# Optimization experiments

Measured on AMD Instinct MI355X. Metric: run time of the kernel, lower is better.

## Reference

```python
import jax, jax.numpy as jnp
from jax import lax
import numpy as np

D_MODEL = 1024
BATCH = 2
SEQ = 8192
DEPTH = 2

PLE_DIM = 256
RET_HEADS = 6
RET_HEAD_DIM = 64
RET_WIDTH = RET_HEADS * RET_HEAD_DIM
POOL_WINDOWS = (2, 4, 8, 16)
POOL_GROUPS = len(POOL_WINDOWS)
POOL_GROUP_DIM = 64
POOL_WIDTH = POOL_GROUPS * POOL_GROUP_DIM
MLSTM_HEADS = 4
MLSTM_HEAD_DIM = 96
MLSTM_WIDTH = MLSTM_HEADS * MLSTM_HEAD_DIM
MLSTM_CONV = 4
MIX_WIDTH = RET_WIDTH + POOL_WIDTH + MLSTM_WIDTH
IN_WIDTH = 4 * RET_WIDTH + POOL_WIDTH + 4 * MLSTM_WIDTH + 2 * MLSTM_HEADS
CHUNK = 128
D_FF = -(-8 * D_MODEL // (3 * 256)) * 256
ROPE_BASE = 10000.0
EPS = 1e-6


def rmsnorm(x, g):
    xf = x.astype(jnp.float32)
    y = xf * lax.rsqrt(jnp.mean(xf * xf, axis=-1, keepdims=True) + EPS)
    return (y * g.astype(jnp.float32)).astype(x.dtype)


def head_norm(h, g):
    b, s, nh, d = h.shape
    mu = jnp.mean(h, axis=-1, keepdims=True)
    hc = h - mu
    var = jnp.mean(hc * hc, axis=-1, keepdims=True)
    y = (hc * lax.rsqrt(var + EPS)).reshape(b, s, nh * d)
    return y * g.astype(jnp.float32)


def rope(x, pos):
    half = x.shape[-1] // 2
    inv = ROPE_BASE ** (-jnp.arange(half, dtype=jnp.float32) / half)
    ang = pos.astype(jnp.float32)[..., None] * inv
    cos = jnp.cos(ang)[:, :, None, :]
    sin = jnp.sin(ang)[:, :, None, :]
    x1, x2 = x[..., :half], x[..., half:]
    return jnp.concatenate([x1 * cos - x2 * sin, x1 * sin + x2 * cos], axis=-1)


def to_chunks(x):
    b, s, nh, d = x.shape
    return x.reshape(b, s // CHUNK, CHUNK, nh, d).transpose(0, 3, 1, 2, 4)


def from_chunks(y):
    b, nh, nc, c, d = y.shape
    return y.transpose(0, 2, 3, 1, 4).reshape(b, nc * c, nh, d)


def causal_conv(x, w, bias):
    k, c = w.shape
    y = lax.conv_general_dilated(
        x, w[:, None, :].astype(x.dtype), window_strides=(1,),
        padding=((k - 1, 0),), dimension_numbers=("NWC", "WIO", "NWC"),
        feature_group_count=c)
    return y + bias.astype(x.dtype)


def retention(q, k, v, g, pos, gn_gain):
    f32 = jnp.float32
    b, s, _ = q.shape
    nh, d = RET_HEADS, RET_HEAD_DIM
    qh = rope(q.reshape(b, s, nh, d).astype(f32), pos)
    kh = rope(k.reshape(b, s, nh, d).astype(f32), pos) * (d ** -0.5)
    vh = v.reshape(b, s, nh, d).astype(f32)
    log_gamma = jnp.log1p(-(2.0 ** (-5.0 - jnp.arange(nh, dtype=f32))))
    qc, kc, vc = to_chunks(qh), to_chunks(kh), to_chunks(vh)
    idx = jnp.arange(CHUNK, dtype=f32)
    rel = idx[:, None] - idx[None, :]
    decay = jnp.where(rel >= 0, jnp.exp(log_gamma[:, None, None] * jnp.maximum(rel, 0.0)), 0.0)
    scores = jnp.einsum('bhncd,bhnsd->bhncs', qc, kc) * decay[None, :, None]
    y_intra = jnp.einsum('bhncs,bhnse->bhnce', scores, vc)
    zeta = jnp.exp(log_gamma[:, None] * (CHUNK - 1 - idx))
    kv = jnp.einsum('bhncd,bhnce->bhnde', kc * zeta[None, :, None, :, None], vc)
    chunk_decay = jnp.exp(log_gamma * CHUNK)[None, :, None, None]

    def step(r, kv_n):
        return chunk_decay * r + kv_n, r

    _, r_prev = lax.scan(step, jnp.zeros((b, nh, d, d), f32), jnp.moveaxis(kv, 2, 0))
    r_prev = jnp.moveaxis(r_prev, 0, 2)
    xi = jnp.exp(log_gamma[:, None] * (idx + 1.0))
    y_cross = jnp.einsum('bhncd,bhnde->bhnce', qc, r_prev) * xi[None, :, None, :, None]
    y = head_norm(from_chunks(y_intra + y_cross), gn_gain)
    return (jax.nn.silu(g.astype(f32)) * y).astype(q.dtype)


def pool_mix(u, w_pool, pool_scale):
    f32 = jnp.float32
    b, s, _ = u.shape
    uf = u.astype(f32)
    csum = jnp.pad(lax.cumsum(uf, axis=1), ((0, 0), (1, 0), (0, 0)))
    t1 = jnp.arange(1, s + 1, dtype=f32)
    outs = []
    for gi, w in enumerate(POOL_WINDOWS):
        lo, hi = gi * POOL_GROUP_DIM, (gi + 1) * POOL_GROUP_DIM
        cs = csum[:, :, lo:hi]
        upper = cs[:, 1:]
        lower = jnp.pad(cs[:, :s + 1 - w], ((0, 0), (w - 1, 0), (0, 0)))
        count = jnp.minimum(t1, float(w))[None, :, None]
        outs.append((upper - lower) / count - uf[:, :, lo:hi])
    pooled = jnp.stack(outs, axis=2)
    mixed = jnp.einsum('bsgc,gcd->bsgd', pooled, w_pool.astype(f32)).reshape(b, s, POOL_WIDTH)
    return (mixed * pool_scale.astype(f32)).astype(u.dtype)


def mlstm(q, k, v, o, i_pre, f_pre, conv_w, conv_b, b_i, b_f, gn_gain):
    f32 = jnp.float32
    b, s, _ = q.shape
    nh, d = MLSTM_HEADS, MLSTM_HEAD_DIM
    qk = jax.nn.silu(causal_conv(jnp.concatenate([q, k], axis=-1).astype(f32), conv_w.astype(f32), conv_b))
    qh = qk[..., :MLSTM_WIDTH].reshape(b, s, nh, d) * (d ** -0.5)
    kh = qk[..., MLSTM_WIDTH:].reshape(b, s, nh, d)
    vh = v.reshape(b, s, nh, d).astype(f32)
    log_i = i_pre.astype(f32) + b_i.astype(f32)
    log_f = jax.nn.log_sigmoid(f_pre.astype(f32) + b_f.astype(f32))
    nc = s // CHUNK
    qc, kc, vc = to_chunks(qh), to_chunks(kh), to_chunks(vh)
    li = log_i.reshape(b, nc, CHUNK, nh).transpose(0, 3, 1, 2)
    lf = log_f.reshape(b, nc, CHUNK, nh).transpose(0, 3, 1, 2)
    bcum = lax.cumsum(lf, axis=3)
    b_last = bcum[..., -1]
    causal = jnp.tril(jnp.ones((CHUNK, CHUNK), dtype=bool))
    log_d = jnp.where(causal, bcum[..., :, None] - bcum[..., None, :] + li[..., None, :], -jnp.inf)
    log_w = b_last[..., None] - bcum + li
    a = jnp.max(log_w, axis=-1)
    kw = kc * jnp.exp(log_w - a[..., None])[..., None]
    kv_loc = jnp.einsum('bhncd,bhnce->bhnde', kw, vc)
    n_loc = jnp.sum(kw, axis=3)

    def step(carry, xs):
        c_st, n_st, m_st = carry
        kv_n, n_n, a_n, bl_n = xs
        m_new = jnp.maximum(bl_n + m_st, a_n)
        s_old = jnp.exp(bl_n + m_st - m_new)
        s_new = jnp.exp(a_n - m_new)
        c_new = s_old[..., None, None] * c_st + s_new[..., None, None] * kv_n
        n_new = s_old[..., None] * n_st + s_new[..., None] * n_n
        return (c_new, n_new, m_new), (c_st, n_st, m_st)

    init = (jnp.zeros((b, nh, d, d), f32), jnp.zeros((b, nh, d), f32), jnp.zeros((b, nh), f32))
    xs = (jnp.moveaxis(kv_loc, 2, 0), jnp.moveaxis(n_loc, 2, 0), jnp.moveaxis(a, 2, 0), jnp.moveaxis(b_last, 2, 0))
    _, (c_prev, n_prev, m_prev) = lax.scan(step, init, xs)
    c_prev = jnp.moveaxis(c_prev, 0, 2)
    n_prev = jnp.moveaxis(n_prev, 0, 2)
    m_prev = jnp.moveaxis(m_prev, 0, 2)
    log_inter = bcum + m_prev[..., None]
    m_row = jnp.maximum(log_inter, jnp.max(log_d, axis=-1))
    sc = jnp.einsum('bhncd,bhnsd->bhncs', qc, kc) * jnp.exp(log_d - m_row[..., None])
    inter = jnp.exp(log_inter - m_row)
    num = jnp.einsum('bhncs,bhnse->bhnce', sc, vc) + inter[..., None] * jnp.einsum('bhncd,bhnde->bhnce', qc, c_prev)
    den = jnp.sum(sc, axis=-1) + inter * jnp.einsum('bhncd,bhnd->bhnc', qc, n_prev)
    den = jnp.maximum(jnp.abs(den), jnp.exp(-m_row))
    h = head_norm(from_chunks(num / den[..., None]), gn_gain)
    return (jax.nn.sigmoid(o.astype(f32)) * h).astype(q.dtype)


def hybrid_layer(x, p_i, positions, norm_mix, w_in, ret_gn, pool_w, pool_scale,
                 conv_w, conv_b, b_igate, b_fgate, mlstm_gn, w_out, norm_ffn,
                 w_gate_up, w_down, norm_ple, w_ple_gate, w_ple_proj):
    h = rmsnorm(x, norm_mix)
    z = h @ w_in
    sizes = [RET_WIDTH] * 4 + [POOL_WIDTH] + [MLSTM_WIDTH] * 4 + [MLSTM_HEADS] * 2
    offs = np.cumsum(sizes)[:-1].tolist()
    (rq, rk, rv, rg, pu, mq, mk, mv, mo, mi, mf) = jnp.split(z, offs, axis=-1)
    y_ret = retention(rq, rk, rv, rg, positions, ret_gn)
    y_pool = pool_mix(pu, pool_w, pool_scale)
    y_ml = mlstm(mq, mk, mv, mo, mi, mf, conv_w, conv_b, b_igate, b_fgate, mlstm_gn)
    x = x + jnp.concatenate([y_ret, y_pool, y_ml], axis=-1) @ w_out
    h = rmsnorm(x, norm_ffn)
    gu = h @ w_gate_up
    x = x + (jax.nn.silu(gu[..., :D_FF]) * gu[..., D_FF:]) @ w_down
    hp = rmsnorm(x, norm_ple)
    x = x + jax.nn.sigmoid(hp @ w_ple_gate) * (p_i @ w_ple_proj)
    return x


def setup_inputs(seed: int = 0) -> dict:
    key = jax.random.key(seed)
    ks = jax.random.split(key, 24)
    f32 = jnp.float32

    def nrm(k, shape, scale):
        return jax.random.normal(k, shape, f32) * scale

    def gain(k, shape):
        return 1.0 + 0.05 * jax.random.normal(k, shape, f32)

    return {
        "x": nrm(ks[0], (BATCH, SEQ, D_MODEL), 1.0),
        "p": nrm(ks[1], (DEPTH, BATCH, SEQ, PLE_DIM), 1.0),
        "positions": jnp.broadcast_to(jnp.arange(SEQ, dtype=jnp.int32), (BATCH, SEQ)),
        "norm_mix": gain(ks[2], (DEPTH, D_MODEL)),
        "w_in": nrm(ks[3], (DEPTH, D_MODEL, IN_WIDTH), D_MODEL ** -0.5),
        "ret_gn": gain(ks[4], (DEPTH, RET_WIDTH)),
        "pool_w": nrm(ks[5], (DEPTH, POOL_GROUPS, POOL_GROUP_DIM, POOL_GROUP_DIM), POOL_GROUP_DIM ** -0.5),
        "pool_scale": gain(ks[6], (DEPTH, POOL_WIDTH)),
        "conv_w": nrm(ks[7], (DEPTH, MLSTM_CONV, 2 * MLSTM_WIDTH), MLSTM_CONV ** -0.5),
        "conv_b": nrm(ks[8], (DEPTH, 2 * MLSTM_WIDTH), 0.02),
        "b_igate": nrm(ks[9], (DEPTH, MLSTM_HEADS), 0.1),
        "b_fgate": jnp.broadcast_to(jnp.linspace(3.0, 6.0, MLSTM_HEADS, dtype=f32), (DEPTH, MLSTM_HEADS)) + nrm(ks[10], (DEPTH, MLSTM_HEADS), 0.1),
        "mlstm_gn": gain(ks[11], (DEPTH, MLSTM_WIDTH)),
        "w_out": nrm(ks[12], (DEPTH, MIX_WIDTH, D_MODEL), MIX_WIDTH ** -0.5),
        "norm_ffn": gain(ks[13], (DEPTH, D_MODEL)),
        "w_gate_up": nrm(ks[14], (DEPTH, D_MODEL, 2 * D_FF), D_MODEL ** -0.5),
        "w_down": nrm(ks[15], (DEPTH, D_FF, D_MODEL), D_FF ** -0.5),
        "norm_ple": gain(ks[16], (DEPTH, D_MODEL)),
        "w_ple_gate": nrm(ks[17], (DEPTH, D_MODEL, D_MODEL), D_MODEL ** -0.5),
        "w_ple_proj": nrm(ks[18], (DEPTH, PLE_DIM, D_MODEL), PLE_DIM ** -0.5),
        "norm_final": gain(ks[19], (D_MODEL,)),
    }


def reference(x, p, positions, norm_mix, w_in, ret_gn, pool_w, pool_scale,
              conv_w, conv_b, b_igate, b_fgate, mlstm_gn, w_out, norm_ffn,
              w_gate_up, w_down, norm_ple, w_ple_gate, w_ple_proj, norm_final):
    for i in range(DEPTH):
        x = hybrid_layer(x, p[i], positions, norm_mix[i], w_in[i], ret_gn[i],
                         pool_w[i], pool_scale[i], conv_w[i], conv_b[i],
                         b_igate[i], b_fgate[i], mlstm_gn[i], w_out[i],
                         norm_ffn[i], w_gate_up[i], w_down[i], norm_ple[i],
                         w_ple_gate[i], w_ple_proj[i])
    return rmsnorm(x, norm_final)
```

## Files before the change

### kernel.hip

```cpp
#ifndef N_LAUNCHES
#define N_LAUNCHES 1
#endif
#include <hip/hip_runtime.h>
#include <hip/hip_cooperative_groups.h>
#include <cstdio>
#include <cstdint>
namespace cg = cooperative_groups;

#define LAS __attribute__((address_space(3)))
typedef unsigned short bf16_t;
typedef short bf16x8 __attribute__((ext_vector_type(8)));
typedef float f32x4 __attribute__((ext_vector_type(4)));
typedef unsigned u32x4 __attribute__((ext_vector_type(4)));
typedef unsigned u32x2 __attribute__((ext_vector_type(2)));

constexpr int T = 16384, DM = 1024, SEQ = 8192, DEPTH = 2, DFF = 2816, INW = 3336, PLE = 256;
constexpr int ZS = 3584;
constexpr int ZQ = 0, ZK = 384, ZV = 768, ZG = 1152, ZYP = 1536, ZMO = 1792, ZMQ = 2176, ZMK = 2560, ZMV = 2944, ZPU = 3328;
constexpr int LDS_BYTES = 147456;
constexpr size_t WL = 29392896;
constexpr size_t O_WIN = 0, O_WOUT = 7340032, O_WGU = 9437184, O_WD = 20971520, O_WPG = 26738688, O_WPP = 28835840, O_WPT = 29360128;
constexpr size_t WS_XB0 = 58785792, WS_Z = 92340224, WS_PB = 209780736, WS_ST = 226557952, WS_GATES = 260112384, WS_SSQ0 = 260636672, WS_SSQ1 = 261685248, WS_SC = 262733824, WS_Z0 = 262739968, WS_BAR = 262752256, WS_END = 262768640;
constexpr size_t ST_ML_OFF = 12582912;
constexpr int ML_ST = 9312;
// ... 337 lines not shown
}

struct Ctx {
    const int* pos; const float *ret_gn, *conv_w, *conv_b, *b_i, *b_f, *ml_gn;
    bf16_t* Z; const float* gates; float* st_ret; float* st_ml; float* sA; float* sB; float* sM; const bf16_t* wpT; float* z0;
};

__device__ __forceinline__ void rope8(float posf, int p, float (&sn)[8], float (&cs)[8]) {
    const f32x4 f0 = *(const f32x4*)(INV_FREQ + 8 * p), f1 = *(const f32x4*)(INV_FREQ + 8 * p + 4);
    const float fr_[8] = {f0.x, f0.y, f0.z, f0.w, f1.x, f1.y, f1.z, f1.w};
#pragma unroll
    for (int i = 0; i < 8; ++i) { float rev = (posf * fr_[i]) * 0.15915494309189535f; rev = rev - floorf(rev); sn[i] = __builtin_amdgcn_sinf(rev); cs[i] = __builtin_amdgcn_cosf(rev); }
}

__device__ __forceinline__ void ret_item_A(LAS unsigned char* lds, const Ctx& X, int item, int tid) {
    asm volatile("" : "+v"(tid));
    const int lane = tid & 63, w = __builtin_amdgcn_readfirstlane(tid >> 6), fr = lane & 15, fq = lane >> 4;
    const int bh = item >> 6, n = item & 63, b = bh / 6, h = bh % 6, tok0 = b * SEQ + n * 128;
    const float l2g = l2gamma(h);
    LAS bf16_t* Kt = (LAS bf16_t*)lds; LAS bf16_t* Vt = Kt + 64 * 136;
    {
        const int c = tid >> 2, p = tid & 3, token = tok0 + c;
        const bf16_t* zr = X.Z + (size_t)token * ZS + h * 64;
        const u32x4 k1 = *(const u32x4*)(zr + ZK + 8 * p), k2 = *(const u32x4*)(zr + ZK + 32 + 8 * p);
        const u32x4 v1 = *(const u32x4*)(zr + ZV + 16 * p), v2 = *(const u32x4*)(zr + ZV + 16 * p + 8);
        float sn[8], cs[8]; rope8((float)X.pos[token], p, sn, cs);
        float a[8], bq[8], o1[8], o2[8]; unpack8(k1, a); unpack8(k2, bq);
        const float sc = 0.125f * exp2f((float)(127 - c) * l2g);
#pragma unroll
        for (int i = 0; i < 8; ++i) { o1[i] = (a[i] * cs[i] - bq[i] * sn[i]) * sc; o2[i] = (a[i] * sn[i] + bq[i] * cs[i]) * sc; }
        store_col8(Kt, 136, 8 * p, c, o1); store_col8(Kt, 136, 32 + 8 * p, c, o2);
        unpack8(v1, a); unpack8(v2, bq);
        store_col8(Vt, 136, 16 * p, c, a); store_col8(Vt, 136, 16 * p + 8, c, bq);
    }
    __syncthreads();
    float* dst = X.st_ret + (size_t)item * 4096;
#pragma unroll
    for (int i = 0; i < 2; ++i) { const int ti = 2 * w + i, mt = ti >> 2, nt = ti & 3; f32x4 acc = {0.f, 0.f, 0.f, 0.f};
#pragma unroll
        for (int ks = 0; ks < 4; ++ks) acc = mma_T(Vt, 136, mt * 16, Kt, 136, nt * 16, ks * 32, acc, fr, fq);
        *(f32x4*)(dst + (mt * 16 + fr) * 64 + nt * 16 + 4 * fq) = acc; }
    __syncthreads();
}

__device__ __forceinline__ void ml_gates(const Ctx& X, int tok0, int h, int lane, float& li0, float& li1, float& bc0, float& bc1, float& blast) {
    const float bi = X.b_i[h], bf = X.b_f[h];
    const float* g0 = X.gates + (size_t)(tok0 + 2 * lane) * 8;
    li0 = g0[h] + bi; li1 = g0[8 + h] + bi;
    const float x0 = g0[4 + h] + bf, x1 = g0[12 + h] + bf;
    const float lf0 = fminf(x0, 0.f) - log1pf(__expf(-fabsf(x0))), lf1 = fminf(x1, 0.f) - log1pf(__expf(-fabsf(x1)));
    const float s = wave_scan_sum(lf0 + lf1, lane);
    bc1 = s; bc0 = s - lf1; blast = __shfl(s, 63);
}
__device__ __forceinline__ void conv8(const bf16_t* zp, int tseq, const float* cw, const float* cb, float (&y)[8]) {
    const f32x4 b0 = *(const f32x4*)cb, b1 = *(const f32x4*)(cb + 4);
    y[0] = b0.x; y[1] = b0.y; y[2] = b0.z; y[3] = b0.w; y[4] = b1.x; y[5] = b1.y; y[6] = b1.z; y[7] = b1.w;
#pragma unroll
    for (int j = 0; j < 4; ++j) { const int dt = j - 3;
        if (tseq + dt >= 0) { const u32x4 raw = *(const u32x4*)(zp + (long)dt * ZS); float x[8]; unpack8(raw, x);
            const f32x4 w0 = *(const f32x4*)(cw + j * 768), w1 = *(const f32x4*)(cw + j * 768 + 4);
            y[0] += w0.x * x[0]; y[1] += w0.y * x[1]; y[2] += w0.z * x[2]; y[3] += w0.w * x[3]; y[4] += w1.x * x[4]; y[5] += w1.y * x[5]; y[6] += w1.z * x[6]; y[7] += w1.w * x[7]; } }
#pragma unroll
    for (int i = 0; i < 8; ++i) y[i] = y[i] * fsigmoid(y[i]);
}

__device__ __forceinline__ void ml_item_A(LAS unsigned char* lds, const Ctx& X, int item, int tid) {
    asm volatile("" : "+v"(tid));
    const int lane = tid & 63, w = __builtin_amdgcn_readfirstlane(tid >> 6), fr = lane & 15, fq = lane >> 4;
    const int bh = item >> 6, n = item & 63, b = bh >> 2, h = bh & 3, tok0 = b * SEQ + n * 128;
    LAS bf16_t* Kt = (LAS bf16_t*)lds; LAS bf16_t* Vt = Kt + 96 * 136; LAS float* wg = (LAS float*)(lds + 56576);
    if (w == 0) {
        float li0, li1, bc0, bc1, blast; ml_gates(X, tok0, h, lane, li0, li1, bc0, bc1, blast);
        const float lw0 = blast - bc0 + li0, lw1 = blast - bc1 + li1, a = wave_max(fmaxf(lw0, lw1));
        wg[2 * lane] = __expf(lw0 - a); wg[2 * lane + 1] = __expf(lw1 - a);
        if (lane == 0) { X.sA[item] = a; X.sB[item] = blast; }
    }
    __syncthreads();
#pragma unroll
    for (int i = 0; i < 3; ++i) { const int pair = tid + 512 * i, part = pair % 12, c = pair / 12, token = tok0 + c, ch = h * 96 + 8 * part;
        float y[8]; conv8(X.Z + (size_t)token * ZS + ZMK + ch, n * 128 + c, X.conv_w + 384 + ch, X.conv_b + 384 + ch, y);
        const float g = wg[c];
#pragma unroll
        for (int k = 0; k < 8; ++k) y[k] *= g;
        store_col8(Kt, 136, 8 * part, c, y);
        const u32x4 v = *(const u32x4*)(X.Z + (size_t)token * ZS + ZMV + ch); unpack8(v, y);
        store_col8(Vt, 136, 8 * part, c, y); }
    for (int i = tid; i < 16 * 128; i += 512) { const int r = i >> 7, c = i & 127; Vt[(96 + r) * 136 + c] = (bf16_t)(r == 0 ? 0x3f80u : 0u); }
    __syncthreads();
    float* dst = X.st_ml + (size_t)item * ML_ST;
#pragma unroll 1
    for (int ti = w; ti < 42; ti += 8) { const int mt = ti / 6, nt = ti % 6; f32x4 acc = {0.f, 0.f, 0.f, 0.f};
#pragma unroll
        for (int ks = 0; ks < 4; ++ks) acc = mma_T(Vt, 136, mt * 16, Kt, 136, nt * 16, ks * 32, acc, fr, fq);
        const int e = mt * 16 + fr;
        if (e < 97) *(f32x4*)(dst + e * 96 + nt * 16 + 4 * fq) = acc; }
    __syncthreads();
}

__device__ __forceinline__ void pool_item(LAS unsigned char* lds, const Ctx& X, int ci, int tid) {
    asm volatile("" : "+v"(tid));
    const int lane = tid & 63, w = __builtin_amdgcn_readfirstlane(tid >> 6), fr = lane & 15, fq = lane >> 4;
    const int tok0 = ci * 128, n = ci & 63;
    LAS bf16_t* Us = (LAS bf16_t*)lds; LAS bf16_t* Ws = (LAS bf16_t*)(lds + 76032); LAS bf16_t* Pl = (LAS bf16_t*)(lds + 112896);
    for (int i = tid; i < 143 * 32; i += 512) { const int r = i >> 5, cch = i & 31; const int tseq = n * 128 - 15 + r;
        u32x4 v = {0u, 0u, 0u, 0u}; if (tseq >= 0) v = *(const u32x4*)(X.Z + (size_t)(tok0 - 15 + r) * ZS + ZPU + 8 * cch);
        *(LAS u32x4*)(Us + r * 264 + 8 * cch) = v; }
    for (int i = tid; i < 2048; i += 512) { const int r = i >> 3, cch = i & 7; *(LAS u32x4*)(Ws + r * 72 + 8 * cch) = *(const u32x4*)(X.wpT + r * 64 + 8 * cch); }
    __syncthreads();
#pragma unroll 1
    for (int g = 0; g < 4; ++g) { const int win = 2 << g;
#pragma unroll 1
        for (int i = 0; i < 2; ++i) { const int task = tid + 512 * i, oct = task & 7, c = task >> 3; float s[8] = {0.f, 0.f, 0.f, 0.f, 0.f, 0.f, 0.f, 0.f}, x[8];
            const LAS bf16_t* up = Us + (15 + c) * 264 + g * 64 + 8 * oct;
            for (int j = 0; j < win; ++j) { unpack8(*(const LAS u32x4*)(up - j * 264), x);
#pragma unroll
                for (int k = 0; k < 8; ++k) s[k] += x[k]; }
            unpack8(*(const LAS u32x4*)up, x);
            const float inv = 1.f / fminf((float)(n * 128 + c + 1), (float)win);
#pragma unroll
            for (int k = 0; k < 8; ++k) s[k] = s[k] * inv - x[k];
            *(LAS u32x4*)(Pl + c * 72 + 8 * oct) = pack8f(s); }
        __syncthreads();
        f32x4 acc[4];
#pragma unroll
        for (int nt = 0; nt < 4; ++nt) { acc[nt] = (f32x4){0.f, 0.f, 0.f, 0.f};
#pragma unroll
            for (int ks = 0; ks < 2; ++ks) acc[nt] = mma_T(Pl, 72, 16 * w, Ws + g * 64 * 72, 72, 16 * nt, 32 * ks, acc[nt], fr, fq); }
        bf16_t* zo = X.Z + (size_t)(tok0 + 16 * w + fr) * ZS + ZYP + g * 64 + 4 * fq;
#pragma unroll
        for (int nt = 0; nt < 4; ++nt) { u32x2 o; o.x = cvt_pk_bf16(acc[nt].x, acc[nt].y); o.y = cvt_pk_bf16(acc[nt].z, acc[nt].w); *(u32x2*)(zo + 16 * nt) = o; }
        __syncthreads(); }
}


__device__ __forceinline__ void t0_item(LAS unsigned char* lds, const Ctx& X, int grp, const bool xf32, const float* x0, const float* x1, const bf16_t* xb0, const bf16_t* xb1, const float* win, const float* gmix, const float* ssq, int tid) {
    asm volatile("" : "+v"(tid));
    const int lane = tid & 63, w = __builtin_amdgcn_readfirstlane(tid >> 6), ksub = lane >> 5, cl = lane & 31;
    const int col = grp * 32 + cl, src_col = col < 768 ? col : 1792 + (col - 768);
    LAS float* red = (LAS float*)lds;
    float a0 = 0.f, a1 = 0.f;
    const float* wp = win + (size_t)(128 * w + ksub) * INW + src_col;
#pragma unroll 8
    for (int i = 0; i < 64; ++i) { const int k = 128 * w + 2 * i + ksub; const float wv = wp[(size_t)(2 * i) * INW] * gmix[k];
        float xa, xc; if (xf32) { xa = x0[k]; xc = x1[k]; } else { xa = bflo((unsigned)xb0[k]); xc = bflo((unsigned)xb1[k]); } a0 += xa * wv; a1 += xc * wv; }
    red[((w * 2 + ksub) * 2 + 0) * 32 + cl] = a0; red[((w * 2 + ksub) * 2 + 1) * 32 + cl] = a1;
    __syncthreads();
    if (tid < 64) { const int bb = tid >> 5; float s = 0.f;
#pragma unroll
        for (int j = 0; j < 16; ++j) s += red[(j * 2 + bb) * 32 + cl];
        X.z0[bb * 1536 + col] = s * row_rs(ssq, bb * SEQ); }
    __syncthreads();
}

__device__ __forceinline__ void scan_phase(const Ctx& X, int gtid, int nthreads) {
    asm volatile("" : "+v"(gtid));
    for (int idx = gtid; idx < 49152 + 8 * ML_ST; idx += nthreads) {
        if (idx < 49152) {
            const int bh = idx >> 12, el = idx & 4095, h = bh % 6; const float cd = exp2f(128.f * l2gamma(h));
            float* p = X.st_ret + (size_t)bh * 64 * 4096 + el; float st = 0.f;
#pragma unroll 1
            for (int n0 = 0; n0 < 64; n0 += 32) { float kv[32];
#pragma unroll
                for (int j = 0; j < 32; ++j) kv[j] = p[(size_t)(n0 + j) * 4096];
#pragma unroll
                for (int j = 0; j < 32; ++j) { p[(size_t)(n0 + j) * 4096] = st; st = cd * st + kv[j]; } }
        } else {
            const int j0 = idx - 49152, bh = j0 / ML_ST, el = j0 % ML_ST;
            float* p = X.st_ml + (size_t)bh * 64 * ML_ST + el; float st = 0.f, m = 0.f;
#pragma unroll 1
            for (int n0 = 0; n0 < 64; n0 += 32) { float kv[32];
#pragma unroll
                for (int j = 0; j < 32; ++j) kv[j] = p[(size_t)(n0 + j) * ML_ST];
#pragma unroll
                for (int j = 0; j < 32; ++j) { const int item = bh * 64 + n0 + j; const float a = X.sA[item], bl = X.sB[item];
                    p[(size_t)(n0 + j) * ML_ST] = st; if (el == 0) X.sM[item] = m;
                    const float mn = fmaxf(bl + m, a), so = __expf(bl + m - mn), sw = __expf(a - mn);
                    st = so * st + sw * kv[j]; m = mn; } }
        }
    }
}

__device__ __forceinline__ void ret_item_C(LAS unsigned char* lds, const Ctx& X, int item, int tid) {
    asm volatile("" : "+v"(tid));
    const int lane = tid & 63, w = __builtin_amdgcn_readfirstlane(tid >> 6), fr = lane & 15, fq = lane >> 4;
    const int bh = item >> 6, n = item & 63, b = bh / 6, h = bh % 6, tok0 = b * SEQ + n * 128;
    const float l2g = l2gamma(h);
    LAS bf16_t* Qs = (LAS bf16_t*)lds; LAS bf16_t* Ks = Qs + 128 * 72; LAS bf16_t* Vt = Ks + 128 * 72; LAS bf16_t* Ps = Vt + 64 * 136; LAS bf16_t* Rt = Ps + 128 * 136;
    bf16_t* gp = X.Z + (size_t)(tok0 + 16 * w + fr) * ZS + ZG + h * 64 + 4 * fq;
    u32x2 gpre[4];
#pragma unroll
    for (int nt = 0; nt < 4; ++nt) gpre[nt] = *(const u32x2*)(gp + 16 * nt);
    {
        const int c = tid >> 2, p = tid & 3, token = tok0 + c;
        const bf16_t* zr = X.Z + (size_t)token * ZS + h * 64;
        const u32x4 q1 = *(const u32x4*)(zr + ZQ + 8 * p), q2 = *(const u32x4*)(zr + ZQ + 32 + 8 * p);
        const u32x4 k1 = *(const u32x4*)(zr + ZK + 8 * p), k2 = *(const u32x4*)(zr + ZK + 32 + 8 * p);
        const u32x4 v1 = *(const u32x4*)(zr + ZV + 16 * p), v2 = *(const u32x4*)(zr + ZV + 16 * p + 8);
        const float* rsrc = X.st_ret + (size_t)item * 4096 + (tid >> 3) * 64 + (tid & 7) * 8;
        const f32x4 r0 = *(const f32x4*)rsrc, r1 = *(const f32x4*)(rsrc + 4);
        float sn[8], cs[8]; rope8((float)X.pos[token], p, sn, cs);
        float a[8], bq[8], o1[8], o2[8];
        unpack8(q1, a); unpack8(q2, bq);
#pragma unroll
        for (int i = 0; i < 8; ++i) { o1[i] = a[i] * cs[i] - bq[i] * sn[i]; o2[i] = a[i] * sn[i] + bq[i] * cs[i]; }
        *(LAS u32x4*)(Qs + c * 72 + 8 * p) = pack8f(o1); *(LAS u32x4*)(Qs + c * 72 + 32 + 8 * p) = pack8f(o2);
        unpack8(k1, a); unpack8(k2, bq);
#pragma unroll
        for (int i = 0; i < 8; ++i) { o1[i] = (a[i] * cs[i] - bq[i] * sn[i]) * 0.125f; o2[i] = (a[i] * sn[i] + bq[i] * cs[i]) * 0.125f; }
        *(LAS u32x4*)(Ks + c * 72 + 8 * p) = pack8f(o1); *(LAS u32x4*)(Ks + c * 72 + 32 + 8 * p) = pack8f(o2);
        unpack8(v1, a); unpack8(v2, bq);
        store_col8(Vt, 136, 16 * p, c, a); store_col8(Vt, 136, 16 * p + 8, c, bq);
        *(LAS u32x4*)(Rt + (tid >> 3) * 72 + (tid & 7) * 8) = pack8(r0, r1);
    }
    __syncthreads();
    const int nks = (w >> 1) + 1;
    const int crow = 16 * w + fr;
#pragma unroll
    for (int nt = 0; nt < 8; ++nt) {
        if (nt < 2 * nks) {
            f32x4 s = {0.f, 0.f, 0.f, 0.f};
            if (nt <= w) {
#pragma unroll
                for (int ks = 0; ks < 2; ++ks) s = mma_T(Qs, 72, 16 * w, Ks, 72, 16 * nt, 32 * ks, s, fr, fq);
                const int s0 = 16 * nt + 4 * fq; float pv[4] = {s.x, s.y, s.z, s.w};
#pragma unroll
                for (int j = 0; j < 4; ++j) { const int d = crow - (s0 + j); pv[j] = d >= 0 ? pv[j] * exp2f((float)d * l2g) : 0.f; }
                if (n == 0 && w == 0 && nt == 0) {
                    const float* zq = X.z0 + b * 1536 + h * 64 + lane;
                    const float p00 = wave_sum(zq[0] * zq[384]) * 0.125f;
                    if (lane == 0) pv[0] = p00; }
                s = (f32x4){pv[0], pv[1], pv[2], pv[3]};
            }
            u32x2 o; o.x = cvt_pk_bf16(s.x, s.y); o.y = cvt_pk_bf16(s.z, s.w);
            *(LAS u32x2*)(Ps + crow * 136 + 16 * nt + 4 * fq) = o;
        }
    }
    __syncthreads();
    f32x4 y[4];
    const float xi = exp2f((float)(crow + 1) * l2g);
#pragma unroll
    for (int nt = 0; nt < 4; ++nt) { y[nt] = (f32x4){0.f, 0.f, 0.f, 0.f};
#pragma unroll
        for (int ks = 0; ks < 2; ++ks) y[nt] = mma_T(Qs, 72, 16 * w, Rt, 72, 16 * nt, 32 * ks, y[nt], fr, fq);
        y[nt] = y[nt] * xi; }
#pragma unroll
    for (int ks = 0; ks < 4; ++ks) if (ks < nks) {
#pragma unroll
        for (int nt = 0; nt < 4; ++nt) y[nt] = mma_T(Ps, 136, 16 * w, Vt, 136, 16 * nt, 32 * ks, y[nt], fr, fq); }
    float sum = 0.f;
#pragma unroll
    for (int nt = 0; nt < 4; ++nt) sum += (y[nt].x + y[nt].y) + (y[nt].z + y[nt].w);
    sum += __shfl_xor(sum, 16); sum += __shfl_xor(sum, 32);
    const float mu = sum * (1.f / 64.f); float var = 0.f;
#pragma unroll
    for (int nt = 0; nt < 4; ++nt) { y[nt] = y[nt] - mu; var += sumsq4(y[nt]); }
    var += __shfl_xor(var, 16); var += __shfl_xor(var, 32);
    const float rstd = rsqrtf(var * (1.f / 64.f) + 1e-6f);
    const float* gn = X.ret_gn + h * 64 + 4 * fq;
#pragma unroll
    for (int nt = 0; nt < 4; ++nt) { const u32x2 gw = gpre[nt]; const f32x4 gg = *(const f32x4*)(gn + 16 * nt);
        const float g0 = bflo(gw.x), g1 = bfhi(gw.x), g2 = bflo(gw.y), g3 = bfhi(gw.y);
        const f32x4 o = y[nt] * rstd * gg;
        u32x2 ov; ov.x = cvt_pk_bf16(g0 * fsigmoid(g0) * o.x, g1 * fsigmoid(g1) * o.y); ov.y = cvt_pk_bf16(g2 * fsigmoid(g2) * o.z, g3 * fsigmoid(g3) * o.w);
        *(u32x2*)(gp + 16 * nt) = ov; }
    __syncthreads();
}

__device__ __forceinline__ void ml_item_C(LAS unsigned char* lds, const Ctx& X, int item, int tid) {
    asm volatile("" : "+v"(tid));
    const int lane = tid & 63, w = __builtin_amdgcn_readfirstlane(tid >> 6), fr = lane & 15, fq = lane >> 4;
    const int bh = item >> 6, n = item & 63, b = bh >> 2, h = bh & 3, tok0 = b * SEQ + n * 128;
    LAS bf16_t* Qs = (LAS bf16_t*)lds; LAS bf16_t* Ks = Qs + 128 * 104; LAS bf16_t* Vt = Ks + 128 * 104; LAS bf16_t* Ps = Vt + 112 * 136; LAS bf16_t* Ct = Ps + 128 * 136;
    LAS float* uS = (LAS float*)(lds + 141824); LAS float* MS = uS + 128; LAS float* inS = MS + 128; LAS float* emS = inS + 128;
    bf16_t* op = X.Z + (size_t)(tok0 + 16 * w + fr) * ZS + ZMO + h * 96 + 4 * fq;
    u32x2 opre[6];
#pragma unroll
    for (int nt = 0; nt < 6; ++nt) opre[nt] = *(const u32x2*)(op + 16 * nt);
    if (w == 0) {
        float li0, li1, bc0, bc1, blast; ml_gates(X, tok0, h, lane, li0, li1, bc0, bc1, blast);
        const float mprev = X.sM[item];
        const float u0 = li0 - bc0, u1 = li1 - bc1;
        const float incl = wave_scan_max(fmaxf(u0, u1), lane);
        float excl = __shfl_up(incl, 1); if (lane == 0) excl = -INFINITY;
        const float gm0 = fmaxf(excl, u0), gm1 = fmaxf(gm0, u1);
        const float M0 = fmaxf(mprev, gm0), M1 = fmaxf(mprev, gm1);
        uS[2 * lane] = u0; uS[2 * lane + 1] = u1; MS[2 * lane] = M0; MS[2 * lane + 1] = M1;
        inS[2 * lane] = __expf(mprev - M0); inS[2 * lane + 1] = __expf(mprev - M1);
        emS[2 * lane] = __expf(-(bc0 + M0)); emS[2 * lane + 1] = __expf(-(bc1 + M1));
    }
#pragma unroll
    for (int i = 0; i < 3; ++i) { const int pair = tid + 512 * i, part = pair % 12, c = pair / 12, token = tok0 + c, ch = h * 96 + 8 * part;
        float y[8]; conv8(X.Z + (size_t)token * ZS + ZMQ + ch, n * 128 + c, X.conv_w + ch, X.conv_b + ch, y);
#pragma unroll
        for (int k = 0; k < 8; ++k) y[k] *= 0.10206207261596577f;
        *(LAS u32x4*)(Qs + c * 104 + 8 * part) = pack8f(y);
        conv8(X.Z + (size_t)token * ZS + ZMK + ch, n * 128 + c, X.conv_w + 384 + ch, X.conv_b + 384 + ch, y);
        *(LAS u32x4*)(Ks + c * 104 + 8 * part) = pack8f(y);
        const u32x4 v = *(const u32x4*)(X.Z + (size_t)token * ZS + ZMV + ch); unpack8(v, y);
        store_col8(Vt, 136, 8 * part, c, y); }
    for (int i = tid; i < 16 * 128; i += 512) { const int r = i >> 7, c = i & 127; Vt[(96 + r) * 136 + c] = (bf16_t)(r == 0 ? 0x3f80u : 0u); }
    { const float* src = X.st_ml + (size_t)item * ML_ST;
      for (int i = tid; i < 97 * 12; i += 512) { const int e = i / 12, c8 = i % 12; const f32x4 a = *(const f32x4*)(src + e * 96 + 8 * c8), bq = *(const f32x4*)(src + e * 96 + 8 * c8 + 4);
          *(LAS u32x4*)(Ct + e * 104 + 8 * c8) = pack8(a, bq); }
      for (int i = tid; i < 15 * 12; i += 512) { const int e = 97 + i / 12, c8 = i % 12; *(LAS u32x4*)(Ct + e * 104 + 8 * c8) = (u32x4){0u, 0u, 0u, 0u}; } }
    __syncthreads();
    const int nks = (w >> 1) + 1;
    const int crow = 16 * w + fr;
    const float Mc = MS[crow];
#pragma unroll
    for (int nt = 0; nt < 8; ++nt) {
        if (nt < 2 * nks) {
            f32x4 s = {0.f, 0.f, 0.f, 0.f};
            if (nt <= w) {
#pragma unroll
                for (int ks = 0; ks < 3; ++ks) s = mma_T(Qs, 104, 16 * w, Ks, 104, 16 * nt, 32 * ks, s, fr, fq);
                const int s0 = 16 * nt + 4 * fq; float pv[4] = {s.x, s.y, s.z, s.w};
                const f32x4 us = *(const LAS f32x4*)(uS + s0); const float uu[4] = {us.x, us.y, us.z, us.w};
#pragma unroll
                for (int j = 0; j < 4; ++j) pv[j] = (s0 + j <= crow) ? pv[j] * __expf(uu[j] - Mc) : 0.f;
                if (n == 0 && w == 0 && nt == 0) {
                    const float* zq = X.z0 + b * 1536 + 768 + h * 96; const float* cwq = X.conv_w + 3 * 768 + h * 96; const float* cbq = X.conv_b + h * 96;
                    float part = 0.f;
#pragma unroll
                    for (int rep = 0; rep < 2; ++rep) { const int d = lane + 64 * rep;
                        if (d < 96) { float qv = cbq[d] + cwq[d] * zq[d], kv = cbq[384 + d] + cwq[384 + d] * zq[384 + d];
                            qv = qv * fsigmoid(qv) * 0.10206207261596577f; kv = kv * fsigmoid(kv); part += qv * kv; } }
                    const float s00 = wave_sum(part) * __expf(uS[0] - MS[0]);
                    if (lane == 0) pv[0] = s00; }
                s = (f32x4){pv[0], pv[1], pv[2], pv[3]};
            }
            u32x2 o; o.x = cvt_pk_bf16(s.x, s.y); o.y = cvt_pk_bf16(s.z, s.w);
            *(LAS u32x2*)(Ps + crow * 136 + 16 * nt + 4 * fq) = o;
        }
    }
    __syncthreads();
    f32x4 y[7];
    const float inter = inS[crow];
#pragma unroll
    for (int nt = 0; nt < 7; ++nt) { y[nt] = (f32x4){0.f, 0.f, 0.f, 0.f};
#pragma unroll
        for (int ks = 0; ks < 3; ++ks) y[nt] = mma_T(Qs, 104, 16 * w, Ct, 104, 16 * nt, 32 * ks, y[nt], fr, fq);
        y[nt] = y[nt] * inter; }
#pragma unroll
    for (int ks = 0; ks < 4; ++ks) if (ks < nks) {
#pragma unroll
        for (int nt = 0; nt < 7; ++nt) y[nt] = mma_T(Ps, 136, 16 * w, Vt, 136, 16 * nt, 32 * ks, y[nt], fr, fq); }
    const float den_raw = __shfl(y[6].x, fr);
    const float rden = 1.f / fmaxf(fabsf(den_raw), emS[crow]);
    float sum = 0.f;
#pragma unroll
    for (int nt = 0; nt < 6; ++nt) { y[nt] = y[nt] * rden; sum += (y[nt].x + y[nt].y) + (y[nt].z + y[nt].w); }
    sum += __shfl_xor(sum, 16); sum += __shfl_xor(sum, 32);
    const float mu = sum * (1.f / 96.f); float var = 0.f;
#pragma unroll
    for (int nt = 0; nt < 6; ++nt) { y[nt] = y[nt] - mu; var += sumsq4(y[nt]); }
    var += __shfl_xor(var, 16); var += __shfl_xor(var, 32);
    const float rstd = rsqrtf(var * (1.f / 96.f) + 1e-6f);
    const float* gn = X.ml_gn + h * 96 + 4 * fq;
#pragma unroll
    for (int nt = 0; nt < 6; ++nt) { const u32x2 ow = opre[nt]; const f32x4 gg = *(const f32x4*)(gn + 16 * nt);
        const f32x4 o = y[nt] * rstd * gg;
        u32x2 ov; ov.x = cvt_pk_bf16(fsigmoid(bflo(ow.x)) * o.x, fsigmoid(bfhi(ow.x)) * o.y); ov.y = cvt_pk_bf16(fsigmoid(bflo(ow.y)) * o.z, fsigmoid(bfhi(ow.y)) * o.w);
        *(u32x2*)(op + 16 * nt) = ov; }
    __syncthreads();
}

__device__ __forceinline__ void transpose_item(const float* W, int ldw, int src0, int nvalid, const float* gain, bf16_t* Bt, int K, int r0, int k0, LAS float* scr, int lane) {
    const int c4 = (lane & 15) * 4, kq = lane >> 4;
    f32x4 v[16];
#pragma unroll
    for (int i = 0; i < 16; ++i) { const int kk = 4 * i + kq; v[i] = (f32x4){0.f, 0.f, 0.f, 0.f};
        if (c4 < nvalid) v[i] = *(const f32x4*)(W + (size_t)(k0 + kk) * ldw + src0 + c4);
        if (gain) v[i] = v[i] * gain[k0 + kk]; }
#pragma unroll
    for (int i = 0; i < 16; ++i) { LAS float* d = scr + (4 * i + kq) * 65 + c4; d[0] = v[i].x; d[1] = v[i].y; d[2] = v[i].z; d[3] = v[i].w; }
    asm volatile("s_waitcnt lgkmcnt(0)" ::: "memory");
    const int c = lane & 7;
#pragma unroll
    for (int j = 0; j < 8; ++j) { const int nn = (lane >> 3) + 8 * j; const LAS float* s = scr + (8 * c) * 65 + nn;
        u32x4 o; o.x = cvt_pk_bf16(s[0 * 65], s[1 * 65]); o.y = cvt_pk_bf16(s[2 * 65], s[3 * 65]); o.z = cvt_pk_bf16(s[4 * 65], s[5 * 65]); o.w = cvt_pk_bf16(s[6 * 65], s[7 * 65]);
        *(u32x4*)(Bt + (size_t)(r0 + nn) * K + k0 + 8 * c) = o; }
    asm volatile("s_waitcnt lgkmcnt(0)" ::: "memory");
}

struct Params { const float* in[21]; float* out; unsigned char* ws; int ph_lo, ph_hi; };
template <class Tp> __device__ __forceinline__ Tp* launder(Tp* p) { asm volatile("" : "+s"(p)); return p; }
typedef const __attribute__((address_space(4))) Params* KArgs;
__device__ __forceinline__ KArgs kargs() { KArgs p = (KArgs)__builtin_amdgcn_kernarg_segment_ptr(); asm volatile("" : "+s"(p)); return p; }

__device__ __forceinline__ void convert_weights(const int l, const int i0, const int i1, const int gw, const int NGW, LAS float* scr, const int lane) {
    KArgs P = kargs(); unsigned char* wl = P->ws + (size_t)l * WL;
    for (int it = i0 + gw; it < i1; it += NGW) {
        int r = it;
        if (r < 896) { const int nb = r % 56, kb = r / 56, r0 = nb * 64;
            const int src0 = r0 < 1536 ? r0 : r0 < 1920 ? r0 + 1408 : r0 < 3072 ? r0 - 128 : r0 < 3328 ? r0 - 1536 : r0;
            const int nvalid = r0 < 3328 ? 64 : (r0 == 3328 ? 8 : 0);
            transpose_item(P->in[4] + (size_t)l * DM * INW, INW, src0 < INW ? src0 : 0, nvalid, P->in[3] + l * DM, (bf16_t*)(wl + O_WIN), DM, r0, kb * 64, scr, lane); continue; }
        r -= 896;
        if (r < 256) { const int nb = r % 16, kb = r / 16; transpose_item(P->in[13] + (size_t)l * DM * DM, DM, nb * 64, 64, nullptr, (bf16_t*)(wl + O_WOUT), DM, nb * 64, kb * 64, scr, lane); continue; }
        r -= 256;
        if (r < 1408) { const int nb = r % 88, kb = r / 88, r0 = nb * 64, tile = r0 >> 8, cc0 = r0 & 255, j0 = 128 * tile + (cc0 & 127), src0 = cc0 < 128 ? j0 : DFF + j0;
            transpose_item(P->in[15] + (size_t)l * DM * 2 * DFF, 2 * DFF, src0, 64, P->in[14] + l * DM, (bf16_t*)(wl + O_WGU), DM, r0, kb * 64, scr, lane); continue; }
        r -= 1408;
        if (r < 704) { const int nb = r % 16, kb = r / 16; transpose_item(P->in[16] + (size_t)l * DFF * DM, DM, nb * 64, 64, nullptr, (bf16_t*)(wl + O_WD), DFF, nb * 64, kb * 64, scr, lane); continue; }
        r -= 704;
        if (r < 256) { const int nb = r % 16, kb = r / 16; transpose_item(P->in[18] + (size_t)l * DM * DM, DM, nb * 64, 64, P->in[17] + l * DM, (bf16_t*)(wl + O_WPG), DM, nb * 64, kb * 64, scr, lane); continue; }
        r -= 256;
        { const int nb = r % 16, kb = r / 16; transpose_item(P->in[19] + (size_t)l * PLE * DM, DM, nb * 64, 64, nullptr, (bf16_t*)(wl + O_WPP), PLE, nb * 64, kb * 64, scr, lane); }
    }
}

__device__ __forceinline__ void convert_p(const int l, const int gw, const int NGW, const int lane) {
    KArgs P = kargs(); const float* src = P->in[1] + (size_t)l * T * PLE; bf16_t* dst = (bf16_t*)(P->ws + WS_PB) + (size_t)l * T * PLE;
    for (int m0 = 4 * gw; m0 < T * PLE / 1024; m0 += 4 * NGW) {
        f32x4 v[4][4];
#pragma unroll
        for (int r = 0; r < 4; ++r) { const f32x4* xr = (const f32x4*)(src + (size_t)(m0 + r) * 1024) + lane;
#pragma unroll
            for (int j = 0; j < 4; ++j) v[r][j] = xr[64 * j]; }
#pragma unroll
        for (int r = 0; r < 4; ++r) { u32x2* o = (u32x2*)(dst + (size_t)(m0 + r) * 1024) + lane;
#pragma unroll
            for (int j = 0; j < 4; ++j) { u32x2 w; w.x = cvt_pk_bf16(v[r][j].x, v[r][j].y); w.y = cvt_pk_bf16(v[r][j].z, v[r][j].w); o[64 * j] = w; } }
    }
}

__device__ __forceinline__ Ctx make_ctx(int l) {
    KArgs P = kargs(); unsigned char* ws = P->ws;
    Ctx X;
    X.pos = (const int*)P->in[2]; X.ret_gn = P->in[5] + l * 384; X.conv_w = P->in[8] + l * 3072; X.conv_b = P->in[9] + l * 768; X.b_i = P->in[10] + l * 4; X.b_f = P->in[11] + l * 4; X.ml_gn = P->in[12] + l * 384;
    X.Z = (bf16_t*)(ws + WS_Z); X.gates = (const float*)(ws + WS_GATES); X.st_ret = (float*)(ws + WS_ST); X.st_ml = (float*)(ws + WS_ST + ST_ML_OFF);
    X.sA = (float*)(ws + WS_SC); X.sB = X.sA + 512; X.sM = X.sA + 1024; X.z0 = (float*)(ws + WS_Z0); X.wpT = (const bf16_t*)(ws + (size_t)l * WL + O_WPT);
    return X;
}

__device__ __forceinline__ void run_layer(const int l, LAS unsigned char* lds, const XcdBarrier& xbar, const int G, const int ph_lo, const int ph_hi) {
    int tid = threadIdx.x; const int pb = 1 + 8 * l;
        if (IN_PH(pb + 0)) {
        { KArgs P = kargs(); unsigned char* ws = P->ws;
          pg8::Gemm g{(const bf16_t*)(ws + WS_XB0), (const bf16_t*)(ws + (size_t)l * WL + O_WIN), T, 3584, DM, DM, (const float*)(ws + WS_SSQ0)}; pg8::StaticOrder S; S.init(T, 3584, G, (int)blockIdx.x);
          EpiZ E{(bf16_t*)(ws + WS_Z), (float*)(ws + WS_GATES), (const float*)(ws + WS_SSQ0)}; pg8::gemm_phase<EpiZ, true>(lds, g, S, E);
          if (2 * (S.nwg % G) == G) {
              if ((int)blockIdx.x >= S.nwg % G) {
                  int t_ = threadIdx.x; asm volatile("" : "+v"(t_)); const int w_ = __builtin_amdgcn_readfirstlane(t_ >> 6), rem_ = S.nwg % G;
                  convert_p(l, ((int)blockIdx.x - rem_) * 8 + w_, (G - rem_) * 8, t_ & 63);
                  if (l == 0) convert_weights(1, 0, 1600, ((int)blockIdx.x - rem_) * 8 + w_, (G - rem_) * 8, (LAS float*)(lds + w_ * 16640), t_ & 63); }
          } else { int t_ = threadIdx.x; asm volatile("" : "+v"(t_)); const int w_ = __builtin_amdgcn_readfirstlane(t_ >> 6);
              convert_p(l, (int)blockIdx.x * 8 + w_, G * 8, t_ & 63);
              if (l == 0) convert_weights(1, 0, 1600, (int)blockIdx.x * 8 + w_, G * 8, (LAS float*)(lds + w_ * 16640), t_ & 63); } }
        }
        SEAM(pb + 0);
        if (IN_PH(pb + 1)) {
        { const Ctx X = make_ctx(l);
          for (int it = blockIdx.x; it < 1456; it += G) {
              if (it < 512) ml_item_A(lds, X, it, tid); else if (it < 1280) ret_item_A(lds, X, it - 512, tid); else if (it < 1408) pool_item(lds, X, it - 1280, tid);
              else { KArgs P = kargs(); const float* xs = P->in[0]; const bf16_t* xbs = (const bf16_t*)(P->ws + WS_XB0);
                     t0_item(lds, X, it - 1408, l == 0, xs, xs + (size_t)SEQ * DM, xbs, xbs + (size_t)SEQ * DM, P->in[4] + (size_t)l * DM * INW, P->in[3] + l * DM, (const float*)(P->ws + WS_SSQ0), tid); }
          } }
        }
        SEAM(pb + 1);
        if (IN_PH(pb + 2)) {
        { const Ctx X = make_ctx(l); scan_phase(X, blockIdx.x * 512 + tid, G * 512); }
        }
        SEAM(pb + 2);
        if (IN_PH(pb + 3)) {
        { const Ctx X = make_ctx(l);
          for (int it = blockIdx.x; it < 1280; it += G) {
              if (it < 512) ml_item_C(lds, X, it, tid); else ret_item_C(lds, X, it - 512, tid);
          } }
        }
        SEAM(pb + 3);
        if (IN_PH(pb + 4)) {
        { KArgs P = kargs(); unsigned char* ws = P->ws;
          pg8::Gemm g{(const bf16_t*)(ws + WS_Z) + ZG, (const bf16_t*)(ws + (size_t)l * WL + O_WOUT), T, DM, DM, ZS, nullptr}; pg8::StaticOrder S; S.init(T, DM, G, (int)blockIdx.x);
          EpiRes E{(const bf16_t*)(ws + WS_XB0), (bf16_t*)(ws + WS_XB0), (float*)(ws + WS_SSQ0)}; pg8::gemm_phase<EpiRes, true>(lds, g, S, E); }
        }
        SEAM(pb + 4);
        if (IN_PH(pb + 5)) {
        { KArgs P = kargs(); unsigned char* ws = P->ws;
          pg8::Gemm g{(const bf16_t*)(ws + WS_XB0), (const bf16_t*)(ws + (size_t)l * WL + O_WGU), T, 2 * DFF, DM, DM, (const float*)(ws + WS_SSQ0)}; pg8::StaticOrder S; S.init(T, 2 * DFF, G, (int)blockIdx.x);
          EpiSwiGLU E{(bf16_t*)(ws + WS_Z), (const float*)(ws + WS_SSQ0)}; pg8::gemm_phase<EpiSwiGLU, true>(lds, g, S, E);
          if (l == 0) { int t_ = threadIdx.x; asm volatile("" : "+v"(t_)); const int w_ = __builtin_amdgcn_readfirstlane(t_ >> 6), rem_ = S.nwg % G;
              if (2 * rem_ == G) { if ((int)blockIdx.x >= rem_) convert_weights(1, 1600, 3584, ((int)blockIdx.x - rem_) * 8 + w_, (G - rem_) * 8, (LAS float*)(lds + w_ * 16640), t_ & 63); }
              else convert_weights(1, 1600, 3584, (int)blockIdx.x * 8 + w_, G * 8, (LAS float*)(lds + w_ * 16640), t_ & 63); } }
        }
        SEAM(pb + 5);
        if (IN_PH(pb + 6)) {
        { KArgs P = kargs(); unsigned char* ws = P->ws;
          pg8::Gemm g{(const bf16_t*)(ws + WS_Z), (const bf16_t*)(ws + (size_t)l * WL + O_WD), T, DM, DFF, DFF, nullptr}; pg8::StaticOrder S; S.init(T, DM, G, (int)blockIdx.x);
          EpiRes E{(const bf16_t*)(ws + WS_XB0), (bf16_t*)(ws + WS_ST), (float*)(ws + WS_SSQ1)}; pg8::gemm_phase<EpiRes, true>(lds, g, S, E); }
        }
        SEAM(pb + 6);
        if (IN_PH(pb + 7)) {
        { KArgs P = kargs(); unsigned char* ws = P->ws;
          pg8::Gemm g{(const bf16_t*)(ws + WS_PB) + (size_t)l * T * PLE, (const bf16_t*)(ws + (size_t)l * WL + O_WPP), T, DM, PLE, PLE, nullptr}; pg8::StaticOrder S; S.init(T, DM, G, (int)blockIdx.x);
          EpiProj E{(bf16_t*)(ws + WS_Z)}; pg8::gemm_phase<EpiProj, true>(lds, g, S, E); }
        { KArgs P = kargs(); unsigned char* ws = P->ws;
          pg8::Gemm g{(const bf16_t*)(ws + WS_ST), (const bf16_t*)(ws + (size_t)l * WL + O_WPG), T, DM, DM, DM, (const float*)(ws + WS_SSQ1)}; pg8::StaticOrder S; S.init(T, DM, G, (int)blockIdx.x);
          EpiPle E{(const bf16_t*)(ws + WS_ST), (const bf16_t*)(ws + WS_Z), (bf16_t*)(ws + WS_XB0), (const float*)(ws + WS_SSQ1), (float*)(ws + WS_SSQ0)}; pg8::gemm_phase<EpiPle, true>(lds, g, S, E); }
        }
        SEAM(pb + 7);
    }

__global__ void __launch_bounds__(512, 2) fwd(Params Pun) {
    extern __shared__ __attribute__((aligned(16))) unsigned char lds_raw[];
    LAS unsigned char* lds = (LAS unsigned char*)lds_raw;
    cg::grid_group grid = cg::this_grid();
    const int tid = threadIdx.x, lane = tid & 63, wave = __builtin_amdgcn_readfirstlane(tid >> 6);
    const int G = gridDim.x;

    const int ph_lo = kargs()->ph_lo, ph_hi = kargs()->ph_hi;
    volatile LAS unsigned* bst = (volatile LAS unsigned*)(lds + LDS_BYTES - 16);
    if (tid == 0) { bst[0] = 0u; bst[1] = 0u; }
    __syncthreads();
    const XcdBarrier xbar = xcd_barrier_post((unsigned*)(kargs()->ws + WS_BAR), bst);
    if (IN_PH(0)) {
        KArgs P = kargs(); unsigned char* ws = P->ws;
        const int gw = blockIdx.x * 8 + wave, NGW = G * 8;
        LAS float* scr = (LAS float*)(lds + wave * 16640);
        convert_weights(0, 0, 3584, gw, NGW, scr, lane);
        bf16_t* XB0 = (bf16_t*)(ws + WS_XB0); float* SSQ0 = (float*)(ws + WS_SSQ0);
        for (int m0 = 4 * gw; m0 < T; m0 += 4 * NGW) {
            f32x4 v[4][4]; float s[4];
#pragma unroll
            for (int r = 0; r < 4; ++r) { const f32x4* xr = (const f32x4*)(P->in[0] + (size_t)(m0 + r) * DM) + lane;
#pragma unroll
                for (int j = 0; j < 4; ++j) v[r][j] = xr[64 * j]; }
#pragma unroll
            for (int r = 0; r < 4; ++r) { s[r] = 0.f;
#pragma unroll
                for (int j = 0; j < 4; ++j) s[r] += sumsq4(v[r][j]);
                s[r] = wave_sum(s[r]);
                u32x2* o = (u32x2*)(XB0 + (size_t)(m0 + r) * DM) + lane;
#pragma unroll
                for (int j = 0; j < 4; ++j) { u32x2 w; w.x = cvt_pk_bf16(v[r][j].x, v[r][j].y); w.y = cvt_pk_bf16(v[r][j].z, v[r][j].w); o[64 * j] = w; }
                if (lane < 16) SSQ0[(size_t)(m0 + r) * 16 + lane] = lane == 0 ? s[r] : 0.f; }
        }
        for (int o = blockIdx.x * 512 + tid; o < 2 * 16384; o += G * 512) {
            const int l = o >> 14, rem = o & 16383, g = rem >> 12, d = (rem >> 6) & 63, c = rem & 63;
            const float v = P->in[6][(size_t)l * 16384 + g * 4096 + c * 64 + d] * P->in[7][l * 256 + g * 64 + d];
            ((bf16_t*)(ws + (size_t)l * WL + O_WPT))[rem] = (bf16_t)(cvt_pk_bf16(v, v) & 0xffffu);
        }
    }
    if (ph_hi == 0x7fffffff) GRID_SYNC();
    SEAM(0);
    run_layer(0, lds, xbar, G, ph_lo, ph_hi);
    run_layer(1, lds, xbar, G, ph_lo, ph_hi);
    if (IN_PH(17)) { KArgs P = kargs(); float* outp = P->out; const bf16_t* xbf = (const bf16_t*)(P->ws + WS_XB0); const float* sq = (const float*)(P->ws + WS_SSQ0);
      const int gw = blockIdx.x * 8 + wave, NGW = G * 8;
      for (int m = gw; m < T; m += NGW) {
        const float rs = row_rs(sq, m);
        const u32x4* xr = (const u32x4*)(xbf + (size_t)m * DM) + lane;
        const f32x4* gp = (const f32x4*)(P->in[20]); f32x4* o = (f32x4*)(outp + (size_t)m * DM);
#pragma unroll
        for (int j = 0; j < 2; ++j) { const u32x4 w = xr[64 * j]; const int c4 = 2 * (lane + 64 * j);
            const f32x4 a = {bflo(w.x), bfhi(w.x), bflo(w.y), bfhi(w.y)}, b = {bflo(w.z), bfhi(w.z), bflo(w.w), bfhi(w.w)};
            o[c4] = a * rs * gp[c4]; o[c4 + 1] = b * rs * gp[c4 + 1]; }
      } }
}

extern "C" void kernel_launch(void* const* d_in, const int* in_sizes, int n_in, void* d_out, int out_size, void* d_ws, size_t ws_size, hipStream_t stream) {
    static int grid = 0;
    if (grid == 0) {
        if (n_in != 21 || out_size != T * DM || ws_size < WS_END) { fprintf(stderr, "kernel_launch: unexpected shapes (n_in %d out %d ws %zu, need %zu)\n", n_in, out_size, ws_size, (size_t)WS_END); grid = -1; return; }
        int dev = 0, cus = 0, per_cu = 0;
        (void)hipGetDevice(&dev);
        (void)hipDeviceGetAttribute(&cus, hipDeviceAttributeMultiprocessorCount, dev);
        (void)hipFuncSetAttribute((const void*)fwd, hipFuncAttributeMaxDynamicSharedMemorySize, LDS_BYTES);
        (void)hipOccupancyMaxActiveBlocksPerMultiprocessor(&per_cu, (const void*)fwd, 512, LDS_BYTES);
        if (per_cu < 1) per_cu = 1;
        grid = cus * per_cu;
    }
    if (grid < 0) return;
    Params p{};
    for (int i = 0; i < 21; ++i) p.in[i] = (const float*)d_in[i];
    p.out = (float*)d_out; p.ws = (unsigned char*)d_ws;
#if N_LAUNCHES == 1
    (void)hipMemsetAsync((char*)d_ws + WS_BAR, 0, 16384, stream);
    p.ph_lo = 0; p.ph_hi = 18;
    void* args[] = {&p};
    hipError_t e = hipLaunchCooperativeKernel((const void*)fwd, dim3(grid), dim3(512), args, LDS_BYTES, stream);
    if (e != hipSuccess) fprintf(stderr, "cooperative launch failed: %s (grid %d)\n", hipGetErrorString(e), grid);
#else
    for (int k = 0; k < 18; ++k) { p.ph_lo = k; p.ph_hi = k + 1; hipLaunchKernelGGL(fwd, dim3(grid), dim3(512), LDS_BYTES, stream, p); }
#endif
}
```

Measured before the change: 1.282 ms.

## Split pool items into half-chunks and move t0 work into GEMM tail shadow

Pooling work items are split into 64-token halves, doubling their count to give finer load balance in the mixing phase. When the input-projection GEMM leaves an idle tail of workgroups, those idle blocks now run the t0 items (first-token state work) during that phase instead of in the following phase. This is meant to shrink the critical path of phase pb+1 by removing t0 items and balancing pool work. The cost is extra halo loads for the pool halves, duplicated weight staging in LDS, and a more complex conditional schedule whose predicate must match in both phases.

```diff
diff --git a/kernel.hip b/kernel.hip
--- a/kernel.hip
+++ b/kernel.hip
@@ -513,6 +513,41 @@
     __syncthreads();
 }
 
+__device__ __forceinline__ void pool_half_item(LAS unsigned char* lds, const Ctx& X, int hi, int tid) {
+    asm volatile("" : "+v"(tid));
+    const int lane = tid & 63, w = __builtin_amdgcn_readfirstlane(tid >> 6), fr = lane & 15, fq = lane >> 4;
+    const int ci = hi >> 1, hf = hi & 1, tok0 = ci * 128 + 64 * hf, tb = (ci & 63) * 128 + 64 * hf;
+    LAS bf16_t* Us = (LAS bf16_t*)lds; LAS bf16_t* Ws = (LAS bf16_t*)(lds + 76032); LAS bf16_t* Pl = (LAS bf16_t*)(lds + 112896);
+    for (int i = tid; i < 79 * 32; i += 512) { const int r = i >> 5, cch = i & 31; const int tseq = tb - 15 + r;
+        u32x4 v = {0u, 0u, 0u, 0u}; if (tseq >= 0) v = *(const u32x4*)(X.Z + (size_t)(tok0 - 15 + r) * ZS + ZPU + 8 * cch);
+        *(LAS u32x4*)(Us + r * 264 + 8 * cch) = v; }
+    for (int i = tid; i < 2048; i += 512) { const int r = i >> 3, cch = i & 7; *(LAS u32x4*)(Ws + r * 72 + 8 * cch) = *(const u32x4*)(X.wpT + r * 64 + 8 * cch); }
+    __syncthreads();
+    const int rt = w & 3, nt0 = (w >> 2) * 2;
+#pragma unroll 1
+    for (int g = 0; g < 4; ++g) { const int win = 2 << g;
+        { const int oct = tid & 7, c = tid >> 3; float s[8] = {0.f, 0.f, 0.f, 0.f, 0.f, 0.f, 0.f, 0.f}, x[8];
+            const LAS bf16_t* up = Us + (15 + c) * 264 + g * 64 + 8 * oct;
+            for (int j = 0; j < win; ++j) { unpack8(*(const LAS u32x4*)(up - j * 264), x);
+#pragma unroll
+                for (int k = 0; k < 8; ++k) s[k] += x[k]; }
+            unpack8(*(const LAS u32x4*)up, x);
+            const float inv = 1.f / fminf((float)(tb + c + 1), (float)win);
+#pragma unroll
+            for (int k = 0; k < 8; ++k) s[k] = s[k] * inv - x[k];
+            *(LAS u32x4*)(Pl + c * 72 + 8 * oct) = pack8f(s); }
+        __syncthreads();
+        f32x4 acc[2];
+#pragma unroll
+        for (int i = 0; i < 2; ++i) { acc[i] = (f32x4){0.f, 0.f, 0.f, 0.f};
+#pragma unroll
+            for (int ks = 0; ks < 2; ++ks) acc[i] = mma_T(Pl, 72, 16 * rt, Ws + g * 64 * 72, 72, 16 * (nt0 + i), 32 * ks, acc[i], fr, fq); }
+        bf16_t* zo = X.Z + (size_t)(tok0 + 16 * rt + fr) * ZS + ZYP + g * 64 + 4 * fq;
+#pragma unroll
+        for (int i = 0; i < 2; ++i) { u32x2 o; o.x = cvt_pk_bf16(acc[i].x, acc[i].y); o.y = cvt_pk_bf16(acc[i].z, acc[i].w); *(u32x2*)(zo + 16 * (nt0 + i)) = o; }
+        __syncthreads(); }
+}
+
 __device__ __forceinline__ void scan_phase(const Ctx& X, int gtid, int nthreads) {
     asm volatile("" : "+v"(gtid));
     for (int idx = gtid; idx < 49152 + 8 * ML_ST; idx += nthreads) {
@@ -805,7 +840,10 @@
               if ((int)blockIdx.x >= S.nwg % G) {
                   int t_ = threadIdx.x; asm volatile("" : "+v"(t_)); const int w_ = __builtin_amdgcn_readfirstlane(t_ >> 6), rem_ = S.nwg % G;
                   convert_p(l, ((int)blockIdx.x - rem_) * 8 + w_, (G - rem_) * 8, t_ & 63);
-                  if (l == 0) convert_weights(1, 0, 1600, ((int)blockIdx.x - rem_) * 8 + w_, (G - rem_) * 8, (LAS float*)(lds + w_ * 16640), t_ & 63); }
+                  if (l == 0) convert_weights(1, 0, 1600, ((int)blockIdx.x - rem_) * 8 + w_, (G - rem_) * 8, (LAS float*)(lds + w_ * 16640), t_ & 63);
+                  if (G - rem_ >= 48) { __syncthreads();
+                      if ((int)blockIdx.x - rem_ < 48) { const Ctx X0 = make_ctx(l); const float* xs = P->in[0]; const bf16_t* xbs = (const bf16_t*)(ws + WS_XB0);
+                          t0_item(lds, X0, (int)blockIdx.x - rem_, l == 0, xs, xs + (size_t)SEQ * DM, xbs, xbs + (size_t)SEQ * DM, P->in[4] + (size_t)l * DM * INW, P->in[3] + l * DM, (const float*)(ws + WS_SSQ0), t_); } } }
           } else { int t_ = threadIdx.x; asm volatile("" : "+v"(t_)); const int w_ = __builtin_amdgcn_readfirstlane(t_ >> 6);
               convert_p(l, (int)blockIdx.x * 8 + w_, G * 8, t_ & 63);
               if (l == 0) convert_weights(1, 0, 1600, (int)blockIdx.x * 8 + w_, G * 8, (LAS float*)(lds + w_ * 16640), t_ & 63); } }
@@ -813,10 +851,11 @@
         SEAM(pb + 0);
         if (IN_PH(pb + 1)) {
         { const Ctx X = make_ctx(l);
-          for (int it = blockIdx.x; it < 1456; it += G) {
-              if (it < 512) ml_item_A(lds, X, it, tid); else if (it < 1280) ret_item_A(lds, X, it - 512, tid); else if (it < 1408) pool_item(lds, X, it - 1280, tid);
+          const bool t0_in_shadow = (2 * (((T / 256) * 14) % G) == G) && (G - ((T / 256) * 14) % G >= 48);
+          for (int it = blockIdx.x; it < (t0_in_shadow ? 1536 : 1584); it += G) {
+              if (it < 512) ml_item_A(lds, X, it, tid); else if (it < 1280) ret_item_A(lds, X, it - 512, tid); else if (it < 1536) pool_half_item(lds, X, it - 1280, tid);
               else { KArgs P = kargs(); const float* xs = P->in[0]; const bf16_t* xbs = (const bf16_t*)(P->ws + WS_XB0);
-                     t0_item(lds, X, it - 1408, l == 0, xs, xs + (size_t)SEQ * DM, xbs, xbs + (size_t)SEQ * DM, P->in[4] + (size_t)l * DM * INW, P->in[3] + l * DM, (const float*)(P->ws + WS_SSQ0), tid); }
+                     t0_item(lds, X, it - 1536, l == 0, xs, xs + (size_t)SEQ * DM, xbs, xbs + (size_t)SEQ * DM, P->in[4] + (size_t)l * DM * INW, P->in[3] + l * DM, (const float*)(P->ws + WS_SSQ0), tid); }
           } }
         }
         SEAM(pb + 1);
```

Result: no change. 1.275 ms (-0.6%).
